# Optimization experiments

Measured on AMD Instinct MI355X. Metric: run time of the kernel, lower is better.

Reference implementation:

```python
"""Hybrid causal decoder trunk: 4 interleaved layers.

Layer i uses token mixer (i mod 2):
  even layers: multi-head latent attention (low-rank q and kv compression, decoupled rotary key)
  odd layers:  dilated sliding-window attention, three head groups with (window, dilation)
               pairs (128,1), (512,4), (2048,16), merged per position by softmax denominators.
Every layer: x += mixer(rmsnorm(x)); x += conv_ffn(rmsnorm(x)). Final rmsnorm.

Inputs:  x (BATCH, SEQ, D_MODEL) float32, positions (BATCH, SEQ) int32, plus weights.
Output:  (BATCH, SEQ, D_MODEL).
"""
import jax, jax.numpy as jnp
from jax import lax

D_MODEL = 2048
BATCH = 4
SEQ = 4096
DEPTH = 4

N_MIXERS = 2
N_MLA_LAYERS = (DEPTH + N_MIXERS - 1) // N_MIXERS
N_DIL_LAYERS = DEPTH // N_MIXERS

ROPE_THETA = 500000.0
NORM_EPS = 1e-6
ATTN_BLOCK = 128

MLA_HEADS = 16
MLA_Q_RANK = 512
MLA_KV_RANK = 512
MLA_NOPE = 128
MLA_ROPE = 64
MLA_V = 128

DIL_GROUPS = ((128, 1), (512, 4), (2048, 16))
DIL_HEADS = 16
DIL_HEAD_DIM = 128
DIL_ROT = DIL_HEAD_DIM // 4

FFN_HIDDEN = 5632
CONV_WIDTH = 3


def rms_norm(x, g):
    xf = x.astype(jnp.float32)
    y = xf * lax.rsqrt(jnp.mean(xf * xf, axis=-1, keepdims=True) + NORM_EPS)
    return (y * g.astype(jnp.float32)).astype(x.dtype)


def rope(x, positions):
    r = x.shape[-1]
    inv_freq = ROPE_THETA ** (-jnp.arange(0, r, 2, dtype=jnp.float32) / r)
    ang = positions.astype(jnp.float32)[..., None] * inv_freq
    cos = jnp.cos(ang)[:, :, None, :]
    sin = jnp.sin(ang)[:, :, None, :]
    xf = x.astype(jnp.float32)
    x1, x2 = xf[..., : r // 2], xf[..., r // 2:]
    out = jnp.concatenate([x1 * cos - x2 * sin, x2 * cos + x1 * sin], axis=-1)
    return out.astype(x.dtype)


def partial_rope(x, positions):
    return jnp.concatenate([rope(x[..., :DIL_ROT], positions), x[..., DIL_ROT:]], axis=-1)


def dense_causal_attention(q, k, v, scale):
    B, S, H, Dk = q.shape
    nb = S // ATTN_BLOCK
    qb = q.reshape(B, nb, ATTN_BLOCK, H, Dk).transpose(1, 0, 2, 3, 4)
    k_idx = jnp.arange(S)
    starts = jnp.arange(nb) * ATTN_BLOCK

    def one_block(args):
        q_blk, start = args
        s = jnp.einsum('bqhd,bkhd->bhqk', q_blk, k, preferred_element_type=jnp.float32) * scale
        q_idx = start + jnp.arange(ATTN_BLOCK)
        mask = k_idx[None, :] <= q_idx[:, None]
        s = jnp.where(mask, s, -jnp.inf)
        p = jax.nn.softmax(s, axis=-1).astype(v.dtype)
        return jnp.einsum('bhqk,bkhd->bqhd', p, v)

    out = lax.map(one_block, (qb, starts))
    return out.transpose(1, 0, 2, 3, 4).reshape(B, S, H, v.shape[-1])


def mla_mixer(h, positions, wq_a, q_norm, wq_b, wkv_a, kv_norm, wkv_b, wo):
    B, S, _ = h.shape
    q = (rms_norm(h @ wq_a, q_norm) @ wq_b).reshape(B, S, MLA_HEADS, MLA_NOPE + MLA_ROPE)
    q_nope, q_pe = q[..., :MLA_NOPE], rope(q[..., MLA_NOPE:], positions)
    kv_a = h @ wkv_a
    c_kv = kv_a[..., :MLA_KV_RANK]
    k_pe = rope(kv_a[..., None, MLA_KV_RANK:], positions)
    kv = (rms_norm(c_kv, kv_norm) @ wkv_b).reshape(B, S, MLA_HEADS, MLA_NOPE + MLA_V)
    k_nope, v = kv[..., :MLA_NOPE], kv[..., MLA_NOPE:]
    q_full = jnp.concatenate([q_nope, q_pe], axis=-1)
    k_full = jnp.concatenate(
        [k_nope, jnp.broadcast_to(k_pe, (B, S, MLA_HEADS, MLA_ROPE))], axis=-1)
    o = dense_causal_attention(q_full, k_full, v, (MLA_NOPE + MLA_ROPE) ** -0.5)
    return o.reshape(B, S, MLA_HEADS * MLA_V) @ wo


def dilated_group_attention(q, k, v, window, dilation, scale):
    """Causal dilated window: query t attends to t, t-d, t-2d, ..., t-window.
    Keys are gathered by stride (residue classes mod d), then a banded block
    window of span window//d is applied inside each residue class.
    Returns output (B, S, H, hd) and log softmax denominator (B, S, H)."""
    B, S, H, hd = q.shape
    span = window // dilation
    L = S // dilation
    nb = -(-L // ATTN_BLOCK)
    Lp = nb * ATTN_BLOCK
    Q = ATTN_BLOCK

    def to_residue(t):
        t = t.reshape(B, L, dilation, H, hd).transpose(0, 2, 1, 3, 4).reshape(B * dilation, L, H, hd)
        t = jnp.pad(t, ((0, 0), (0, Lp - L), (0, 0), (0, 0)))
        return t.reshape(B * dilation, nb, Q, H, hd)

    def with_prev(t):
        prev = jnp.pad(t[:, :-1], ((0, 0), (1, 0), (0, 0), (0, 0), (0, 0)))
        return jnp.concatenate([prev, t], axis=2)

    qr = to_residue(q)
    kb = with_prev(to_residue(k))
    vb = with_prev(to_residue(v))
    s = jnp.einsum('nbqhd,nbkhd->nbhqk', qr, kb, preferred_element_type=jnp.float32) * scale
    qi = jnp.arange(Q)[:, None]
    ki = jnp.arange(2 * Q)[None, :]
    dist = qi + Q - ki
    band = (dist >= 0) & (dist <= span)
    has_prev = (jnp.arange(nb) > 0)[:, None, None] | (ki >= Q)[None]
    mask = band[None] & has_prev
    s = jnp.where(mask[None, :, None], s, -jnp.inf)
    lse = jax.nn.logsumexp(s, axis=-1)
    p = jnp.exp(s - lse[..., None]).astype(v.dtype)
    o = jnp.einsum('nbhqk,nbkhd->nbqhd', p, vb)
    o = o.reshape(B * dilation, Lp, H, hd)[:, :L]
    o = o.reshape(B, dilation, L, H, hd).transpose(0, 2, 1, 3, 4).reshape(B, S, H, hd)
    lse = lse.transpose(0, 1, 3, 2).reshape(B * dilation, Lp, H)[:, :L]
    lse = lse.reshape(B, dilation, L, H).transpose(0, 2, 1, 3).reshape(B, S, H)
    return o, lse


def dilated_mixer(h, positions, w_in, wo):
    B, S, _ = h.shape
    G = len(DIL_GROUPS)
    qkv = (h @ w_in).reshape(B, S, G, 3, DIL_HEADS, DIL_HEAD_DIM)
    outs, lses = [], []
    for g, (window, dilation) in enumerate(DIL_GROUPS):
        q = partial_rope(qkv[:, :, g, 0], positions)
        k = partial_rope(qkv[:, :, g, 1], positions)
        v = qkv[:, :, g, 2]
        o, l = dilated_group_attention(q, k, v, window, dilation, DIL_HEAD_DIM ** -0.5)
        outs.append(o)
        lses.append(l)
    alpha = jax.nn.softmax(jnp.stack(lses), axis=0)
    o = jnp.einsum('gbsh,gbshd->bshd', alpha, jnp.stack(outs).astype(jnp.float32)).astype(h.dtype)
    return o.reshape(B, S, DIL_HEADS * DIL_HEAD_DIM) @ wo


def conv_ffn(h, w_up, conv_w, conv_b, w_down):
    S = h.shape[1]
    u = h @ w_up
    up = jnp.pad(u, ((0, 0), (CONV_WIDTH - 1, 0), (0, 0)))
    c = conv_b + up[:, 0:S] * conv_w[0]
    for j in range(1, CONV_WIDTH):
        c = c + up[:, j:j + S] * conv_w[j]
    gate, val = c[..., :FFN_HIDDEN], c[..., FFN_HIDDEN:]
    return (jax.nn.silu(gate) * val) @ w_down


def setup_inputs(seed: int = 0) -> dict:
    key = jax.random.key(seed)
    ks = iter(jax.random.split(key, 32))

    def w(shape, fan_in):
        return jax.random.normal(next(ks), shape, jnp.float32) * fan_in ** -0.5

    def gain(shape):
        return 1.0 + 0.01 * jax.random.normal(next(ks), shape, jnp.float32)

    NA, ND = N_MLA_LAYERS, N_DIL_LAYERS
    G = len(DIL_GROUPS)
    return {
        "x": jax.random.normal(next(ks), (BATCH, SEQ, D_MODEL), jnp.float32),
        "positions": jnp.broadcast_to(jnp.arange(SEQ, dtype=jnp.int32), (BATCH, SEQ)),
        "attn_norm": gain((DEPTH, D_MODEL)),
        "ffn_norm": gain((DEPTH, D_MODEL)),
        "final_norm": gain((D_MODEL,)),
        "mla_wq_a": w((NA, D_MODEL, MLA_Q_RANK), D_MODEL),
        "mla_q_norm": gain((NA, MLA_Q_RANK)),
        "mla_wq_b": w((NA, MLA_Q_RANK, MLA_HEADS * (MLA_NOPE + MLA_ROPE)), MLA_Q_RANK),
        "mla_wkv_a": w((NA, D_MODEL, MLA_KV_RANK + MLA_ROPE), D_MODEL),
        "mla_kv_norm": gain((NA, MLA_KV_RANK)),
        "mla_wkv_b": w((NA, MLA_KV_RANK, MLA_HEADS * (MLA_NOPE + MLA_V)), MLA_KV_RANK),
        "mla_wo": w((NA, MLA_HEADS * MLA_V, D_MODEL), MLA_HEADS * MLA_V),
        "dil_w_in": w((ND, D_MODEL, G * 3 * DIL_HEADS * DIL_HEAD_DIM), D_MODEL),
        "dil_wo": w((ND, DIL_HEADS * DIL_HEAD_DIM, D_MODEL), DIL_HEADS * DIL_HEAD_DIM),
        "ffn_w_up": w((DEPTH, D_MODEL, 2 * FFN_HIDDEN), D_MODEL),
        "ffn_conv_w": w((DEPTH, CONV_WIDTH, 2 * FFN_HIDDEN), CONV_WIDTH),
        "ffn_conv_b": 0.01 * jax.random.normal(next(ks), (DEPTH, 2 * FFN_HIDDEN), jnp.float32),
        "ffn_w_down": w((DEPTH, FFN_HIDDEN, D_MODEL), FFN_HIDDEN),
    }


def reference(x, positions, attn_norm, ffn_norm, final_norm,
              mla_wq_a, mla_q_norm, mla_wq_b, mla_wkv_a, mla_kv_norm, mla_wkv_b, mla_wo,
              dil_w_in, dil_wo,
              ffn_w_up, ffn_conv_w, ffn_conv_b, ffn_w_down):
    for i in range(DEPTH):
        h = rms_norm(x, attn_norm[i])
        j = i // N_MIXERS
        if i % N_MIXERS == 0:
            x = x + mla_mixer(h, positions, mla_wq_a[j], mla_q_norm[j], mla_wq_b[j],
                              mla_wkv_a[j], mla_kv_norm[j], mla_wkv_b[j], mla_wo[j])
        else:
            x = x + dilated_mixer(h, positions, dil_w_in[j], dil_wo[j])
        h = rms_norm(x, ffn_norm[i])
        x = x + conv_ffn(h, ffn_w_up[i], ffn_conv_w[i], ffn_conv_b[i], ffn_w_down[i])
    return rms_norm(x, final_norm)
```

## Files before the change

kernel.hip:

```cpp
#include <hip/hip_runtime.h>
#include <cstdio>
#include <cstdint>
#ifndef PROBE_DUP
#define PROBE_DUP 0
#endif
namespace pg8 {
#define PG8_LAS __attribute__((address_space(3)))
typedef unsigned short bf16_t;
typedef short bf16x8 __attribute__((ext_vector_type(8)));
typedef float f32x4 __attribute__((ext_vector_type(4)));
typedef unsigned u32x4 __attribute__((ext_vector_type(4)));
constexpr int BM = 256, BK = 64, HALF = 128, HTB = HALF * BK * 2  , STAGE_BYTES = 8 * HTB, NXCD = 8, WGM = 8;

__host__ __device__ __forceinline__ int lds_byte(int r, int c) { const int st = (r >> 4) * 2 + (c >> 5), rr = r & 15, cc = c & 31, ob = rr * 64 + cc * 2; return st * 1024 + (ob ^ (((ob >> 9) & 1) << 5)); }
__host__ __device__ __forceinline__ void stage_rc(int b, int& R, int& C) { const int st = b / 1024, sb = b % 1024, swz = sb ^ (((sb >> 9) & 1) << 5); R = (st >> 1) * 16 + swz / 64; C = (st & 1) * 32 + (swz % 64) / 2; }
__host__ __device__ __forceinline__ int perm32(int rho) { const int n = rho >> 4, i = rho & 15; return 8 * (i >> 2) + 4 * n + (i & 3); }

struct Unit { int pm, pn; };
struct Gemm { const bf16_t* A; const bf16_t* Bt; int M, N, K; };

struct StaticOrder {
    int nM, nN, nwg, G, c;
    __host__ __device__ void init(int M, int N, int G_, int c_) { nM = M / BM; nN = N / BM; nwg = nM * nN; G = G_; c = c_; }
    __host__ __device__ __forceinline__ bool next(int i, Unit& u) const {
// ... 81 lines not shown
#pragma unroll
            for (int ai = 0; ai < 2; ++ai) if (ai == 0 || wr == 0) { PG8_LAS float* b = xh + ((((ai == 0 ? wr : 2) * 4 + wc) * 2 + (fr - 14)) * 4 + fq) * 16;
#pragma unroll
                for (int bj = 0; bj < 2; ++bj)
#pragma unroll
                    for (int n = 0; n < 2; ++n) *(PG8_LAS f32x4*)(b + (bj * 2 + n) * 4) = acc[ai][bj][3][n]; }
            if (wr == 1) { float* hp = HALO + ((size_t)u.pm * 2 + (fr - 14)) * 11264 + ch0;
#pragma unroll
                for (int bj = 0; bj < 2; ++bj)
#pragma unroll
                    for (int n = 0; n < 2; ++n) *(f32x4*)(hp + bj * 5632 + n * 4) = acc[1][bj][3][n]; }
        }
        if (wr == 0) *(PG8_LAS f32x4*)(cwl + wc * 256 + (fq * 16 + fr) * 4) = wv;
        asm volatile("s_waitcnt lgkmcnt(0)" ::: "memory"); __builtin_amdgcn_s_barrier(); asm volatile("" ::: "memory");
        const bool fixtile = (u.pm & 15) != 0;
#pragma unroll
        for (int n = 0; n < 2; ++n) {
            const PG8_LAS float* cwb = cwl + wc * 32 + fq * 8 + n * 4;
#pragma unroll
            for (int ai = 0; ai < 2; ++ai)
#pragma unroll
                for (int m = 0; m < 4; ++m) {
                    f32x4 c[2];
#pragma unroll
                    for (int bj = 0; bj < 2; ++bj) {
                        f32x4 W[4];
#pragma unroll
                        for (int t = 0; t < 4; ++t) W[t] = *(const PG8_LAS f32x4*)(cwb + t * 256 + bj * 128);
                        f32x4 h1 = {0.f, 0.f, 0.f, 0.f}, h2 = {0.f, 0.f, 0.f, 0.f};
                        if (m == 0 && !(ai == 0 && wr == 0)) { const int slot = ai == 0 ? 0 : (wr == 0 ? 1 : 2); const PG8_LAS float* b = xh + (((slot * 4 + wc) * 2) * 4 + fq) * 16 + n * 4 + bj * 8;
                            h2 = *(const PG8_LAS f32x4*)b; h1 = *(const PG8_LAS f32x4*)(b + 64); }
#pragma unroll
                        for (int k = 0; k < 4; ++k) { const float cur = acc[ai][bj][m][n][k]; float x1, z;
                            if (m == 0) { x1 = h1[k]; z = fr == 0 ? h2[k] : h1[k]; }
                            else { const float p = acc[ai][bj][m > 0 ? m - 1 : 0][n][k]; x1 = PG8_DPP(0.f, p, 0x121); z = PG8_DPP(0.f, p, 0x122); }
                            const float t1 = PG8_DPP(x1, cur, 0x111), t2 = PG8_DPP(z, cur, 0x112);
                            c[bj][k] = W[3][k] + W[0][k] * t2 + W[1][k] * t1 + W[2][k] * cur; }
                        __builtin_amdgcn_sched_barrier(0);
                    }
                    const int row = u.pm * BM + ai * HALF + wr * 64 + m * 16 + fr;
                    if (ai == 0 && m == 0 && wr == 0 && fixtile && fr < 2) {
                        float* fp = FIX + ((size_t)u.pm * 2 + fr) * 11264 + ch0 + n * 4;
                        *(f32x4*)fp = c[0]; *(f32x4*)(fp + 5632) = c[1];
                    } else {
                        f32x4 a;
#pragma unroll
                        for (int k = 0; k < 4; ++k) { const float g = c[0][k]; a[k] = g * __builtin_amdgcn_rcpf(1.0f + __builtin_amdgcn_exp2f(-1.4426950408889634f * g)) * c[1][k]; }
                        u32x2 w; w.x = cvt_pk_bf16(a[0], a[1]); w.y = cvt_pk_bf16(a[2], a[3]);
                        *(u32x2*)(ACT + (size_t)row * 5632 + ch0 + n * 4) = w;
                    }
                    asm volatile("" ::: "memory"); __builtin_amdgcn_sched_barrier(0);
                }
        }
    }
};
struct EpiQMla {
    PG8_NOPRE
    static constexpr bool PERM = true, AFTER_DRAIN = false;
    bf16_t* Q; const float* cosT; const float* sinT;
    __device__ __forceinline__ void operator()(const f32x4 (&acc)[2][2][4][2], const Unit& u, int wr, int wc, int fr, int fq, int ui) const {
        const int row0 = u.pm * BM + wr * 64 + fr;
        if (u.pn < 8) {
            const int col0 = u.pn * BM + wc * 32 + 8 * fq;
#pragma unroll
            for (int ai = 0; ai < 2; ++ai)
#pragma unroll
                for (int m = 0; m < 4; ++m) { bf16_t* rowp = Q + (size_t)(row0 + ai * HALF + m * 16) * 3072 + col0;
#pragma unroll
                    for (int bj = 0; bj < 2; ++bj) *(u32x4*)(rowp + bj * HALF) = pack8bf(acc[ai][bj][m][0], acc[ai][bj][m][1]); }
        } else {
            const int head = 4 * (u.pn - 8) + wc, i0 = 8 * fq;
#pragma unroll
            for (int ai = 0; ai < 2; ++ai)
#pragma unroll
                for (int m = 0; m < 4; ++m) { const int row = row0 + ai * HALF + m * 16;
                    const f32x4 c0 = *(const f32x4*)(cosT + (size_t)row * 32 + i0), c1 = *(const f32x4*)(cosT + (size_t)row * 32 + i0 + 4);
                    const f32x4 s0 = *(const f32x4*)(sinT + (size_t)row * 32 + i0), s1 = *(const f32x4*)(sinT + (size_t)row * 32 + i0 + 4);
                    const f32x4 x1a = acc[ai][0][m][0], x1b = acc[ai][0][m][1], x2a = acc[ai][1][m][0], x2b = acc[ai][1][m][1];
                    const f32x4 y1a = x1a * c0 - x2a * s0, y1b = x1b * c1 - x2b * s1, y2a = x2a * c0 + x1a * s0, y2b = x2b * c1 + x1b * s1;
                    bf16_t* dst = Q + (size_t)row * 3072 + 2048 + head * 64 + i0;
                    *(u32x4*)dst = pack8bf(y1a, y1b); *(u32x4*)(dst + 32) = pack8bf(y2a, y2b); }
        }
    }
};
struct EpiQkvDil {
    PG8_NOPRE
    static constexpr bool PERM = true, AFTER_DRAIN = false;
    bf16_t* O; const float* cosT; const float* sinT;
    __device__ __forceinline__ void operator()(const f32x4 (&acc)[2][2][4][2], const Unit& u, int wr, int wc, int fr, int fq, int ui) const {
        const int row0 = u.pm * BM + wr * 64 + fr;
        const int g = u.pn / 24, rem = u.pn - g * 24, t = rem >> 3, T = rem & 7, sh = 2 * g;
        const size_t plane = ((size_t)(g * 3 + t) * 16 + 2 * T) * 4;
        if (t == 2 || wc != 0) {
            const int dim0 = wc * 32 + 8 * fq;
#pragma unroll
            for (int ai = 0; ai < 2; ++ai)
#pragma unroll
                for (int m = 0; m < 4; ++m) { const int row = row0 + ai * HALF + m * 16, b = row >> 12, s = row & 4095, sp = ((s & ((1 << sh) - 1)) << (12 - sh)) + (s >> sh);
#pragma unroll
                    for (int bj = 0; bj < 2; ++bj) *(u32x4*)(O + ((plane + bj * 4 + b) * 4096 + sp) * 128 + dim0) = pack8bf(acc[ai][bj][m][0], acc[ai][bj][m][1]); }
        } else {
            const int hh = fq >> 1, i0 = 8 * (fq & 1);
#pragma unroll
            for (int ai = 0; ai < 2; ++ai)
#pragma unroll
                for (int m = 0; m < 4; ++m) { const int row = row0 + ai * HALF + m * 16, b = row >> 12, s = row & 4095, sp = ((s & ((1 << sh) - 1)) << (12 - sh)) + (s >> sh);
// ... 430 lines not shown
    if (threadIdx.x == 0) {
        __attribute__((address_space(1))) unsigned* barg_ = (__attribute__((address_space(1))) unsigned*)b.bar; unsigned bx_ = b.x;
        asm volatile("" : "+s"(barg_), "+s"(bx_)); unsigned* bar = (unsigned*)barg_;
        __builtin_amdgcn_s_waitcnt(0);
        unsigned nloc = b.st[0], nx = b.st[1];
        if (nloc == 0u) { xcd_barrier_complete(bar, bx_, nloc, nx); b.st[0] = nloc; b.st[1] = nx; }
        const unsigned old = xb_add(&bar[XB_XSUB(bx_)], 1u);
        const unsigned gen = old / nloc;
        if (old + 1u == (gen + 1u) * nloc) {
            __builtin_amdgcn_fence(__ATOMIC_RELEASE, "agent");
            asm volatile("s_waitcnt vmcnt(0)" ::: "memory");
            const unsigned og = xb_add(&bar[XB_TOP], 1u);
            const unsigned tg = og / nx;
            if (og + 1u == (tg + 1u) * nx) xb_add(&bar[XB_TOPGEN], 1u);
            else XB_SPIN(xb_ld(&bar[XB_TOPGEN]) == tg, bar);
            __builtin_amdgcn_fence(__ATOMIC_ACQUIRE, "agent");
            xb_add(&bar[XB_XGEN(bx_)], 1u);
            asm volatile("s_waitcnt vmcnt(0)" ::: "memory");
        } else {
            XB_SPIN(xb_ld(&bar[XB_XGEN(bx_)]) == gen, bar);
            __builtin_amdgcn_fence(__ATOMIC_ACQUIRE, "agent");
            asm volatile("s_waitcnt vmcnt(0)" ::: "memory");
        }
    }
    __syncthreads();
}


__device__ __forceinline__ const void* karg(int k) {
    const __attribute__((address_space(4))) char* kp = (const __attribute__((address_space(4))) char*)__builtin_amdgcn_kernarg_segment_ptr();
    asm volatile("" : "+s"(kp));
    return *(const void* const __attribute__((address_space(4)))*)(kp + 8 * k);
}
#define LANE_IDS() int tid_ = threadIdx.x; asm volatile("" : "+v"(tid_)); const int tid = tid_, lane = tid & 63, wave = __builtin_amdgcn_readfirstlane(tid >> 6); (void)tid; (void)lane; (void)wave
struct Frame {
    LAS unsigned char* lds;
    volatile LAS unsigned* MISC;
    gu32* ctl;
    int vcu, G;
    float* out; unsigned char* wsb;
};
#define SWZ_XOR(v, m) __uint_as_float((unsigned)__builtin_amdgcn_ds_swizzle((int)__float_as_uint(v), (((m) << 10) | 0x1f)))
__device__ __forceinline__ float xor32(float v) { auto rr = __builtin_amdgcn_permlane32_swap(__float_as_uint(v), __float_as_uint(v), false, false); return __uint_as_float((threadIdx.x & 32) ? rr[0] : rr[1]); }
__device__ __forceinline__ float xor1(float v) { return __uint_as_float((unsigned)__builtin_amdgcn_update_dpp(0, (int)__float_as_uint(v), 0xB1, 0xF, 0xF, true)); }
__device__ __forceinline__ float wave_sum(float v) {
    v += SWZ_XOR(v, 1); v += SWZ_XOR(v, 2); v += SWZ_XOR(v, 4); v += SWZ_XOR(v, 8); v += SWZ_XOR(v, 16);
    auto rr = __builtin_amdgcn_permlane32_swap(__float_as_uint(v), __float_as_uint(v), false, false);
    return __uint_as_float(rr[0]) + __uint_as_float(rr[1]);
}
__device__ __forceinline__ float dot4(const f32x4 a) { return (a.x * a.x + a.y * a.y) + (a.z * a.z + a.w * a.w); }

template <int KIND> __device__ __forceinline__ int dest_row(int n) {
    if constexpr (KIND == 0) return n;
    else if constexpr (KIND == 4) { const int v = n >= FF, c = v ? n - FF : n; return 256 * (c >> 7) + 128 * v + (c & 127); }
    else if constexpr (KIND == 1) {
        const int h = n / 192, d = n - h * 192;
        if (d < 128) return h * 128 + d;
        const int i = d - 128, t = h >> 2, hh = h & 3;
        return 2048 + 256 * t + 32 * hh + (i < 32 ? i : 128 + (i - 32));
    } else {
        const int g = n / 6144, r = n - g * 6144, t = r >> 11, r2 = r & 2047, h = r2 >> 7, d = r2 & 127;
        if (t == 2) return n;
        const int T = h >> 1, hh = h & 1;
        const int tc = d < 16 ? 16 * hh + d : (d < 32 ? 128 + 16 * hh + (d - 16) : hh * 128 + d);
        return g * 6144 + t * 2048 + T * 256 + tc;
    }
}
template <int KIND> __device__ __forceinline__ void p0_transpose_item(const float* W, int K, int N, bf16* WT, int row_off, LAS float* scr, int item, int lane) {
    const int nblk = N / 32, kb = item / nblk, nb = item - kb * nblk, k0 = 64 * kb, n0 = 32 * nb;
#pragma unroll 8
    for (int i = 0; i < 32; ++i) { const int kk = 2 * i + (lane >> 5); scr[kk * 33 + (lane & 31)] = W[(size_t)(k0 + kk) * N + n0 + (lane & 31)]; }
    LDS_WAIT(); asm volatile("" ::: "memory");
    const int c = lane & 7;
#pragma unroll
    for (int j = 0; j < 4; ++j) { const int n = (lane >> 3) + 8 * j; const LAS float* s = scr + (8 * c) * 33 + n;
        v4u o; o.x = pk2(s[0 * 33], s[1 * 33]); o.y = pk2(s[2 * 33], s[3 * 33]); o.z = pk2(s[4 * 33], s[5 * 33]); o.w = pk2(s[6 * 33], s[7 * 33]);
        *(GAS v4u*)(WT + (size_t)(row_off + dest_row<KIND>(n0 + n)) * K + k0 + 8 * c) = o; }
    LDS_WAIT(); asm volatile("" ::: "memory");
}
__device__ const double kRopeRev[32] = {
    0.15915494309189535, 0.10561541722123227, 0.0700865215877985, 0.046509502471476706, 0.03086376340470123, 0.020481231595318977, 0.013591370636193905, 0.009019250376164549,
    0.005985185712713705, 0.00397177664679776, 0.002635675898667414, 0.001749037788521446, 0.001160663641240061, 0.0007702178288757531, 0.0005111175045375439, 0.00033917820861925017,
    0.00022507907903927653, 0.00014936275542995963, 9.911730936901935e-05, 6.577436917438735e-05, 4.364795279280289e-05, 2.8964835496204437e-05, 1.9221100684944863e-05, 1.2755146204410543e-05,
    8.464330808241401e-06, 5.616940400618127e-06, 3.727408601915352e-06, 2.473512961630074e-06, 1.6414262627950345e-06, 1.0892524995776498e-06, 7.228293068832865e-07, 4.796704226907546e-07};

__device__ __forceinline__ void norm_rows_bf16(Frame& F, const float* src, const float* gain, bf16* dst) {
    LANE_IDS();
    const int gw = F.vcu * NWAVES + wave, NGW = F.G * NWAVES;
    f32x4 g[8];
#pragma unroll
    for (int j = 0; j < 8; ++j) g[j] = *(const f32x4*)(gain + 4 * lane + 256 * j);
    for (int m = gw; m < M; m += NGW) {
        const GAS f32x4* xr = (const GAS f32x4*)(src + (size_t)m * DM) + lane;
        f32x4 v[8]; float s = 0.f;
#pragma unroll
        for (int j = 0; j < 8; ++j) { v[j] = xr[64 * j]; s += dot4(v[j]); }
        const float r = 1.0f / sqrtf(wave_sum(s) * (1.0f / DM) + EPS);
        GAS v2u* o8 = (GAS v2u*)(dst + (size_t)m * DM) + lane;
#pragma unroll
        for (int j = 0; j < 8; ++j) { const f32x4 y = (v[j] * r) * g[j]; v2u w; w.x = pk2(y.x, y.y); w.y = pk2(y.z, y.w); o8[64 * j] = w; }
    }
}
__device__ __forceinline__ void norm_rows_f32_inplace(Frame& F, float* x, const float* gain) {
    LANE_IDS();
    const int gw = F.vcu * NWAVES + wave, NGW = F.G * NWAVES;
    f32x4 g[8];
#pragma unroll
    for (int j = 0; j < 8; ++j) g[j] = *(const f32x4*)(gain + 4 * lane + 256 * j);
    for (int m = gw; m < M; m += NGW) {
        GAS f32x4* xr = (GAS f32x4*)(x + (size_t)m * DM) + lane;
        f32x4 v[8]; float s = 0.f;
#pragma unroll
        for (int j = 0; j < 8; ++j) { v[j] = xr[64 * j]; s += dot4(v[j]); }
        const float r = 1.0f / sqrtf(wave_sum(s) * (1.0f / DM) + EPS);
#pragma unroll
        for (int j = 0; j < 8; ++j) xr[64 * j] = (v[j] * r) * g[j];
    }
}

__device__ __forceinline__ void p0_prologue(Frame& F) {
    LANE_IDS();
    LAS float* scr = (LAS float*)(F.lds + RING_OFF + wave * 16384);
    const int gw = F.vcu * NWAVES + wave, NGW = F.G * NWAVES;
    unsigned char* ws = F.wsb;
    constexpr int I0 = 32 * 16, I1 = 32 * 18, I2 = 8 * 96, I3 = 8 * 128, I4 = 32 * 64, I5 = 32 * 576, I6 = 32 * 64, I7 = 32 * 352, I8 = 88 * 64;
    constexpr int NITEMS = 2 * (I0 + I1 + I2 + I3 + I4 + I5 + I6) + 4 * (I7 + I8);
    for (int it = gw; it < NITEMS; it += NGW) {
        int r = it;
        if (r < 2 * I5) { const int l = r / I5; p0_transpose_item<2>((const float*)karg(12) + (size_t)l * DM * NDIL, DM, NDIL, (bf16*)(ws + WS_WDIL + l * WDIL_STRIDE + WDIL_IN), 0, scr, r - l * I5, lane); continue; } r -= 2 * I5;
        if (r < 4 * I7) { const int l = r / I7; p0_transpose_item<4>((const float*)karg(14) + (size_t)l * DM * NUP, DM, NUP, (bf16*)(ws + WS_WFFN + l * WFFN_STRIDE + WFFN_UP), 0, scr, r - l * I7, lane); continue; } r -= 4 * I7;
        if (r < 4 * I8) { const int l = r / I8; p0_transpose_item<0>((const float*)karg(17) + (size_t)l * FF * DM, FF, DM, (bf16*)(ws + WS_WFFN + l * WFFN_STRIDE + WFFN_DOWN), 0, scr, r - l * I8, lane); continue; } r -= 4 * I8;
        if (r < 2 * I6) { const int l = r / I6; p0_transpose_item<0>((const float*)karg(13) + (size_t)l * DM * DM, DM, DM, (bf16*)(ws + WS_WDIL + l * WDIL_STRIDE + WDIL_WO), 0, scr, r - l * I6, lane); continue; } r -= 2 * I6;
        if (r < 2 * I4) { const int l = r / I4; p0_transpose_item<0>((const float*)karg(11) + (size_t)l * DM * DM, DM, DM, (bf16*)(ws + WS_WMLA + l * WMLA_STRIDE + WMLA_WO), 0, scr, r - l * I4, lane); continue; } r -= 2 * I4;
        if (r < 2 * I3) { const int l = r / I3; p0_transpose_item<0>((const float*)karg(10) + (size_t)l * 512 * NKVB, 512, NKVB, (bf16*)(ws + WS_WMLA + l * WMLA_STRIDE + WMLA_KVB), 0, scr, r - l * I3, lane); continue; } r -= 2 * I3;
        if (r < 2 * I2) { const int l = r / I2; p0_transpose_item<1>((const float*)karg(7) + (size_t)l * 512 * NQB, 512, NQB, (bf16*)(ws + WS_WMLA + l * WMLA_STRIDE + WMLA_QB), 0, scr, r - l * I2, lane); continue; } r -= 2 * I2;
        if (r < 2 * I1) { const int l = r / I1; p0_transpose_item<0>((const float*)karg(8) + (size_t)l * DM * 576, DM, 576, (bf16*)(ws + WS_WMLA + l * WMLA_STRIDE + WMLA_QKVA), 512, scr, r - l * I1, lane); continue; } r -= 2 * I1;
        { const int l = r / I0; p0_transpose_item<0>((const float*)karg(5) + (size_t)l * DM * 512, DM, 512, (bf16*)(ws + WS_WMLA + l * WMLA_STRIDE + WMLA_QKVA), 0, scr, r - l * I0, lane); }
    }
    const int gt = F.vcu * (NWAVES * 64) + tid, NGT = F.G * NWAVES * 64;
    for (int i = gt; i < 2 * 192 * DM / 8; i += NGT) { const int l = i / (192 * DM / 8), e = i - l * (192 * DM / 8);
        *((GAS v4u*)(ws + WS_WMLA + l * WMLA_STRIDE + WMLA_QKVA + (size_t)1088 * DM * 2) + e) = (v4u){0u, 0u, 0u, 0u}; }
    const int* pos = (const int*)karg(1);
    for (int i = gt; i < M * 32; i += NGT) { const int row = i >> 5, k = i & 31;
        const double rev = (double)pos[row] * kRopeRev[k]; const float fr = (float)(rev - __builtin_rint(rev));
        const float c = __builtin_amdgcn_cosf(fr), s = __builtin_amdgcn_sinf(fr);
        ((float*)(ws + WS_COSM))[i] = c; ((float*)(ws + WS_SINM))[i] = s;
        if ((k & 1) == 0) { ((float*)(ws + WS_COSD))[row * 16 + (k >> 1)] = c; ((float*)(ws + WS_SIND))[row * 16 + (k >> 1)] = s; } }
    norm_rows_bf16(F, (const float*)karg(0), (const float*)karg(2), (bf16*)(ws + WS_H));
}

__device__ __forceinline__ void mla_mid(Frame& F, int j) {
    LANE_IDS();
    const int gw = F.vcu * NWAVES + wave, NGW = F.G * NWAVES;
    unsigned char* ws = F.wsb;
    const float* qkva = (const float*)(ws + WS_S + S_QKVA);
    bf16* QN = (bf16*)(ws + WS_S + S_QN); bf16* CK = (bf16*)(ws + WS_S + S_CKVN); bf16* KPE = (bf16*)(ws + WS_S + S_KPE);
    const float* gq = (const float*)karg(6) + j * 512; const float* gk = (const float*)karg(9) + j * 512;
    const float* cosM = (const float*)(ws + WS_COSM); const float* sinM = (const float*)(ws + WS_SINM);
    f32x4 g1[2], g2[2];
#pragma unroll
    for (int t = 0; t < 2; ++t) { g1[t] = *(const f32x4*)(gq + 4 * lane + 256 * t); g2[t] = *(const f32x4*)(gk + 4 * lane + 256 * t); }
    for (int m = gw; m < M; m += NGW) {
        const float* row = qkva + (size_t)m * NQKVA;
        f32x4 a[2], c[2];
#pragma unroll
        for (int t = 0; t < 2; ++t) { a[t] = *(const GAS f32x4*)(row + 4 * lane + 256 * t); c[t] = *(const GAS f32x4*)(row + 512 + 4 * lane + 256 * t); }
        const float kp = row[1024 + lane];
        const float cs = cosM[(size_t)m * 32 + (lane & 31)], sn = sinM[(size_t)m * 32 + (lane & 31)];
        const float ra = 1.0f / sqrtf(wave_sum(dot4(a[0]) + dot4(a[1])) * (1.0f / 512) + EPS);
        const float rc = 1.0f / sqrtf(wave_sum(dot4(c[0]) + dot4(c[1])) * (1.0f / 512) + EPS);
#pragma unroll
        for (int t = 0; t < 2; ++t) { const f32x4 y = (a[t] * ra) * g1[t], z = (c[t] * rc) * g2[t]; v2u w;
            w.x = pk2(y.x, y.y); w.y = pk2(y.z, y.w); *((GAS v2u*)(QN + (size_t)m * 512 + 256 * t) + lane) = w;
            w.x = pk2(z.x, z.y); w.y = pk2(z.z, z.w); *((GAS v2u*)(CK + (size_t)m * 512 + 256 * t) + lane) = w; }
        const float pp = xor32(kp);
        const float ro = lane < 32 ? kp * cs - pp * sn : kp * cs + pp * sn;
        const float rn = xor1(ro);
        if ((lane & 1) == 0) *(GAS unsigned*)(KPE + (size_t)m * 64 + lane) = pk2(ro, rn);
    }
}

__device__ __forceinline__ void ffn_conv(Frame& F, int layer) {
    LANE_IDS();
    const int gw = F.vcu * NWAVES + wave, NGW = F.G * NWAVES;
    unsigned char* ws = F.wsb;
    const bf16* U = (const bf16*)(ws + WS_S + S_U); bf16* ACT = (bf16*)(ws + WS_S + S_ACT);
    const float* cw = (const float*)karg(15) + (size_t)layer * 3 * NUP; const float* cb = (const float*)karg(16) + (size_t)layer * NUP;
    constexpr int NSTRIP = M / 32, NCW = FF / 512, NIT = NSTRIP * NCW;
    for (int it = gw; it < NIT; it += NGW) {
        const int strip = it / NCW, cwv = it - strip * NCW, c0 = cwv * 512 + lane * 8, t0 = strip * 32;
        float wg[3][8], wv[3][8], bg[8], bv[8];
#pragma unroll
        for (int k = 0; k < 3; ++k)
#pragma unroll
            for (int e = 0; e < 8; e += 4) { const f32x4 a = *(const f32x4*)(cw + (size_t)k * NUP + c0 + e), b = *(const f32x4*)(cw + (size_t)k * NUP + FF + c0 + e);
                wg[k][e] = a.x; wg[k][e + 1] = a.y; wg[k][e + 2] = a.z; wg[k][e + 3] = a.w; wv[k][e] = b.x; wv[k][e + 1] = b.y; wv[k][e + 2] = b.z; wv[k][e + 3] = b.w; }
#pragma unroll
        for (int e = 0; e < 8; e += 4) { const f32x4 a = *(const f32x4*)(cb + c0 + e), b = *(const f32x4*)(cb + FF + c0 + e);
            bg[e] = a.x; bg[e + 1] = a.y; bg[e + 2] = a.z; bg[e + 3] = a.w; bv[e] = b.x; bv[e + 1] = b.y; bv[e + 2] = b.z; bv[e + 3] = b.w; }
        float g2[8], g1[8], v2[8], v1[8];
        if ((t0 & (SEQ - 1)) == 0) {
#pragma unroll
            for (int e = 0; e < 8; ++e) { g2[e] = 0.f; g1[e] = 0.f; v2[e] = 0.f; v1[e] = 0.f; }
        } else {
            const v4u a2 = *(const GAS v4u*)(U + (size_t)(t0 - 2) * NUP + c0), a1 = *(const GAS v4u*)(U + (size_t)(t0 - 1) * NUP + c0);
            const v4u b2 = *(const GAS v4u*)(U + (size_t)(t0 - 2) * NUP + FF + c0), b1 = *(const GAS v4u*)(U + (size_t)(t0 - 1) * NUP + FF + c0);
#pragma unroll
            for (int q = 0; q < 4; ++q) { g2[2 * q] = bf_lo(a2[q]); g2[2 * q + 1] = bf_hi(a2[q]); g1[2 * q] = bf_lo(a1[q]); g1[2 * q + 1] = bf_hi(a1[q]);
                                          v2[2 * q] = bf_lo(b2[q]); v2[2 * q + 1] = bf_hi(b2[q]); v1[2 * q] = bf_lo(b1[q]); v1[2 * q + 1] = bf_hi(b1[q]); }
        }
#pragma unroll 4
        for (int r = 0; r < 32; ++r) {
            const v4u a0 = *(const GAS v4u*)(U + (size_t)(t0 + r) * NUP + c0), b0 = *(const GAS v4u*)(U + (size_t)(t0 + r) * NUP + FF + c0);
            float g0[8], v0[8], o[8];
#pragma unroll
            for (int q = 0; q < 4; ++q) { g0[2 * q] = bf_lo(a0[q]); g0[2 * q + 1] = bf_hi(a0[q]); v0[2 * q] = bf_lo(b0[q]); v0[2 * q + 1] = bf_hi(b0[q]); }
#pragma unroll
            for (int e = 0; e < 8; ++e) {
                const float gt_ = bg[e] + wg[0][e] * g2[e] + wg[1][e] * g1[e] + wg[2][e] * g0[e];
                const float vl = bv[e] + wv[0][e] * v2[e] + wv[1][e] * v1[e] + wv[2][e] * v0[e];
                o[e] = gt_ / (1.0f + __expf(-gt_)) * vl;
                g2[e] = g1[e]; g1[e] = g0[e]; v2[e] = v1[e]; v1[e] = v0[e]; }
            v4u w; w.x = pk2(o[0], o[1]); w.y = pk2(o[2], o[3]); w.z = pk2(o[4], o[5]); w.w = pk2(o[6], o[7]);
            *(GAS v4u*)(ACT + (size_t)(t0 + r) * FF + c0) = w;
        }
    }
}

__device__ __forceinline__ void dil_merge(Frame& F) {
    LANE_IDS();
    const int gw = F.vcu * NWAVES + wave, NGW = F.G * NWAVES;
    unsigned char* ws = F.wsb;
    const bf16* OG = (const bf16*)(ws + WS_S + S_OG); const float* LSE = (const float*)(ws + WS_S + S_LSE); bf16* AO = (bf16*)(ws + WS_S + S_AO_DIL);
    for (int m = gw; m < M; m += NGW) {
        const int b = m >> 12, s = m & (SEQ - 1);
        const size_t sp0 = s, sp1 = (size_t)(s & 3) * (SEQ / 4) + (s >> 2), sp2 = (size_t)(s & 15) * (SEQ / 16) + (s >> 4);
#pragma unroll
        for (int j = 0; j < 4; ++j) { const int col = 8 * lane + 512 * j, head = col >> 7, dim = col & 127;
            const size_t r0 = ((size_t)(0 * 16 + head) * BATCH + b) * SEQ + sp0, r1 = ((size_t)(1 * 16 + head) * BATCH + b) * SEQ + sp1, r2 = ((size_t)(2 * 16 + head) * BATCH + b) * SEQ + sp2;
            const float l0 = LSE[r0], l1 = LSE[r1], l2 = LSE[r2];
            const float mx = fmaxf(l0, fmaxf(l1, l2)); float e0 = __expf(l0 - mx), e1 = __expf(l1 - mx), e2 = __expf(l2 - mx);
            const float inv = 1.0f / (e0 + e1 + e2); e0 *= inv; e1 *= inv; e2 *= inv;
            const v4u a = *(const GAS v4u*)(OG + r0 * 128 + dim), bb = *(const GAS v4u*)(OG + r1 * 128 + dim), c = *(const GAS v4u*)(OG + r2 * 128 + dim);
            v4u w;
#pragma unroll
            for (int q = 0; q < 4; ++q) w[q] = pk2(e0 * bf_lo(a[q]) + e1 * bf_lo(bb[q]) + e2 * bf_lo(c[q]), e0 * bf_hi(a[q]) + e1 * bf_hi(bb[q]) + e2 * bf_hi(c[q]));
            *(GAS v4u*)(AO + (size_t)m * DM + col) = w; }
    }
}

__device__ __forceinline__ void ffn_fixup(Frame& F, int layer, int pm) {
    LANE_IDS();
    if ((pm & 15) == 0) return;
    unsigned char* ws = F.wsb;
    const float* HALO = (const float*)(ws + WS_HALO); const float* FIX = (const float*)(ws + WS_FIX); bf16* ACT = (bf16*)(ws + WS_S + S_ACT);
    const float* cw = (const float*)karg(15) + (size_t)layer * 3 * NUP;
    for (int idx = tid; idx < 2 * (FF / 8); idx += NWAVES * 64) { const int rs = idx / (FF / 8), ch = (idx - rs * (FF / 8)) * 8;
        float o[8];
#pragma unroll
        for (int e = 0; e < 8; e += 4) {
            f32x4 cg = *(const GAS f32x4*)(FIX + ((size_t)pm * 2 + rs) * NUP + ch + e), cv = *(const GAS f32x4*)(FIX + ((size_t)pm * 2 + rs) * NUP + FF + ch + e);
            const f32x4 u1g = *(const GAS f32x4*)(HALO + ((size_t)(pm - 1) * 2 + 1) * NUP + ch + e), u1v = *(const GAS f32x4*)(HALO + ((size_t)(pm - 1) * 2 + 1) * NUP + FF + ch + e);
            const f32x4 u2g = *(const GAS f32x4*)(HALO + ((size_t)(pm - 1) * 2 + 0) * NUP + ch + e), u2v = *(const GAS f32x4*)(HALO + ((size_t)(pm - 1) * 2 + 0) * NUP + FF + ch + e);
            const f32x4 w0g = *(const f32x4*)(cw + ch + e), w0v = *(const f32x4*)(cw + FF + ch + e), w1g = *(const f32x4*)(cw + NUP + ch + e), w1v = *(const f32x4*)(cw + NUP + FF + ch + e);
            if (rs == 0) { cg = cg + w1g * u1g + w0g * u2g; cv = cv + w1v * u1v + w0v * u2v; } else { cg = cg + w0g * u1g; cv = cv + w0v * u1v; }
#pragma unroll
            for (int k = 0; k < 4; ++k) o[e + k] = cg[k] * __builtin_amdgcn_rcpf(1.0f + __builtin_amdgcn_exp2f(-1.4426950408889634f * cg[k])) * cv[k]; }
        v4u w; w.x = pk2(o[0], o[1]); w.y = pk2(o[2], o[3]); w.z = pk2(o[4], o[5]); w.w = pk2(o[6], o[7]);
        *(GAS v4u*)(ACT + ((size_t)pm * 256 + rs) * FF + ch) = w; }
}

struct MlaRef {
    const bf16* Q; const bf16* KV; const bf16* KPE; bf16* AO; int vcu;
    __device__ __forceinline__ att::BlockRef operator()(int i) const {
        const int I = vcu + 256 * (i >> 1), bh = I >> 3, x = I & 7, qb = (i & 1) ? 15 - x : x, b = bh >> 4, h = bh & 15;
        const size_t row0 = (size_t)b * SEQ + (size_t)qb * 256;
        att::BlockRef r; r.Q = Q + row0 * NQB + h * 128; r.Qpe = Q + row0 * NQB + 2048 + h * 64;
        r.K = KV + (size_t)b * SEQ * NKVB + h * 256; r.V = r.K + 128; r.Kpe = KPE + (size_t)b * SEQ * 64;
        r.O = AO + row0 * DM + h * 128; r.Lse = nullptr; r.P0 = qb * 256; return r;
    }
};
struct DilRef {
    const bf16* QKV; bf16* OG; float* LSE; int vcu, g;
    __device__ __forceinline__ att::BlockRef operator()(int i) const {
        const int I = vcu + 256 * i, sh = 2 * g, d = 1 << sh, nqbs = 4 - sh;
        const int seq = I >> nqbs, qb = I & ((1 << nqbs) - 1), h = seq & 15, br = seq >> 4, rr = br & (d - 1), b = br >> sh;
        const size_t sp0 = (size_t)rr * (SEQ >> sh), spq = sp0 + (size_t)qb * 256;
        const size_t hb = ((size_t)(g * 3) * 16 + h) * BATCH + b, tstep = (size_t)16 * BATCH * SEQ * 128;
        att::BlockRef r; r.Q = QKV + (hb * SEQ + spq) * 128; r.Qpe = nullptr; r.Kpe = nullptr;
        r.K = QKV + tstep + (hb * SEQ + sp0) * 128; r.V = r.K + tstep;
        const size_t ob = ((size_t)g * 16 + h) * BATCH + b;
        r.O = OG + (ob * SEQ + spq) * 128; r.Lse = LSE + ob * SEQ + spq; r.P0 = qb * 256; return r;
    }
};
template <bool PE, bool SK, bool LSE, bool EARLY, class RefFn>
__device__ __forceinline__ void attn_run(char* lds, const att::Prm& P, int n, const RefFn& ref) {
    att::BlockRef cur = ref(0); att::Seam<PE> S;
    att::swa_prime<PE>(cur, P, lds, S);
    for (int i = 0;; ++i) {
        const bool last = i + 1 >= n;
        const att::BlockRef nxt = last ? cur : ref(i + 1);
        att::swa_block<PE, SK, LSE, EARLY>(cur, nxt, P, lds, S);
        if (last) break;
        cur = nxt;
    }
}

struct Args { const void* in[18]; float* out; unsigned char* ws; };
__global__ void __launch_bounds__(NWAVES * 64, 2) fwd_kernel(Args args) {
    extern __shared__ __attribute__((aligned(16))) unsigned char lds[];
    Frame F;
    F.lds = (LAS unsigned char*)lds;
    F.MISC = (volatile LAS unsigned*)(F.lds + MISC_OFF);
    F.G = gridDim.x; { const int bx = blockIdx.x; F.vcu = (F.G % 8 == 0) ? (bx % 8) * (F.G / 8) + bx / 8 : bx; }
        F.out = args.out; F.wsb = args.ws;
    F.ctl = (gu32*)(args.ws + WS_CTL);
#define ws F.wsb
#define RELAUNDER() asm volatile("" : "+s"(F.vcu), "+s"(F.wsb), "+s"(F.out))
    for (int u = threadIdx.x; u < (LDS_BYTES - LDSCTL_OFF) / 4; u += NWAVES * 64) ((LAS unsigned*)(F.lds + LDSCTL_OFF))[u] = 0u;
    __syncthreads();
    XcdBarrier bar = xcd_barrier_post((unsigned*)(F.ctl + CW_BAR), F.MISC + 8);
#if PROBE_DUP & 1024
#define GRID_BAR() do { xcd_barrier(bar); xcd_barrier(bar); } while (0)
#else
#define GRID_BAR() xcd_barrier(bar)
#endif
    typedef pg8::StaticOrder SO;
#define GEMMR(EpiT, Aptr, Bptr, N_, K_, Eobj, REP_) do { pg8::Gemm g_{(const bf16*)(Aptr), (const bf16*)(Bptr), M, (N_), (K_)}; SO S_; S_.init(M, (N_), F.G, (int)blockIdx.x); \
        pg8::gemm_phase<EpiT, SO, true, true, REP_>(F.lds + RING_OFF, g_, S_, (Eobj)); } while (0)
#define GEMM(EpiT, Aptr, Bptr, N_, K_, Eobj) GEMMR(EpiT, Aptr, Bptr, N_, K_, Eobj, 1)

    bf16* H = (bf16*)(ws + WS_H);
    const float* cosM = (const float*)(ws + WS_COSM); const float* sinM = (const float*)(ws + WS_SINM);
    const float* cosD = (const float*)(ws + WS_COSD); const float* sinD = (const float*)(ws + WS_SIND);

    p0_prologue(F);
#if PROBE_DUP & 64
    p0_prologue(F);
#endif
    GRID_BAR();

    for (int j = 0; j < 2; ++j) {
        {
            RELAUNDER();
            const unsigned char* wl = ws + WS_WMLA + j * WMLA_STRIDE;
            float* QKVA = (float*)(ws + WS_S + S_QKVA); bf16* QN = (bf16*)(ws + WS_S + S_QN); bf16* CK = (bf16*)(ws + WS_S + S_CKVN); bf16* KPE = (bf16*)(ws + WS_S + S_KPE);
            bf16* Q = (bf16*)(ws + WS_S + S_Q); bf16* KV = (bf16*)(ws + WS_S + S_KV); bf16* AO = (bf16*)(ws + WS_S + S_AO_MLA);
            if (j > 0) {
#if PROBE_DUP & 32
            norm_rows_bf16(F, F.out, (const float*)karg(2) + (2 * j) * DM, H);
#endif
            norm_rows_bf16(F, F.out, (const float*)karg(2) + (2 * j) * DM, H); GRID_BAR(); }
            { pg8::EpiF32Store E{QKVA, NQKVA}; GEMM(pg8::EpiF32Store, H, wl + WMLA_QKVA, NQKVA, DM, E); }
            GRID_BAR();
            mla_mid(F, j);
#if PROBE_DUP & 32
            mla_mid(F, j);
#endif
            GRID_BAR();
            { pg8::EpiQMla E{Q, cosM, sinM}; GEMM(pg8::EpiQMla, QN, wl + WMLA_QB, NQB, 512, E); }
            { pg8::EpiBf16Plain E{KV, NKVB}; GEMM(pg8::EpiBf16Plain, CK, wl + WMLA_KVB, NKVB, 512, E); }
            GRID_BAR();
            RELAUNDER();
            { att::Prm P{NQB, NKVB, DM, NQB, 64, 0, SEQ, SEQ, 0.07216878364870322f};
              MlaRef R{Q, KV, KPE, AO, F.vcu};
              attn_run<true, false, false, false>((char*)lds + RING_OFF, P, 4, R);
#if PROBE_DUP & 1
              attn_run<true, false, false, false>((char*)lds + RING_OFF, P, 4, R);
#endif
            }
            GRID_BAR();
#if PROBE_DUP & 128
            { pg8::EpiRes E{(const float*)F.out, (float*)(ws + WS_S + S_KV), DM}; GEMM(pg8::EpiRes, AO, wl + WMLA_WO, DM, DM, E); }
#endif
            { pg8::EpiRes E{j == 0 ? (const float*)karg(0) : (const float*)F.out, F.out, DM}; GEMM(pg8::EpiRes, AO, wl + WMLA_WO, DM, DM, E); }
            GRID_BAR();
        }
        {
            RELAUNDER();
            const int layer = 2 * j; const unsigned char* wl = ws + WS_WFFN + layer * WFFN_STRIDE;
            bf16* ACT = (bf16*)(ws + WS_S + S_ACT);

#if PROBE_DUP & 32
            norm_rows_bf16(F, F.out, (const float*)karg(3) + layer * DM, H);
#endif
            norm_rows_bf16(F, F.out, (const float*)karg(3) + layer * DM, H); GRID_BAR();
            { pg8::EpiUpConv E{ACT, (float*)(ws + WS_HALO), (float*)(ws + WS_FIX), (const float*)karg(15) + (size_t)layer * 3 * NUP, (const float*)karg(16) + (size_t)layer * NUP,
                               (PG8_LAS float*)(F.lds + XH_OFF), (PG8_LAS float*)(F.lds + CWL_OFF)};
              GEMM(pg8::EpiUpConv, H, wl + WFFN_UP, NUP, DM, E);
#if PROBE_DUP & 4
              GEMM(pg8::EpiUpConv, H, wl + WFFN_UP, NUP, DM, E);
#endif
            }
            GRID_BAR();
            { SO S_; S_.init(M, DM, F.G, (int)blockIdx.x); pg8::Unit u_; for (int i = 0; S_.next(i, u_); ++i) ffn_fixup(F, layer, u_.pm);
              asm volatile("s_waitcnt vmcnt(0)" ::: "memory"); __syncthreads(); }
#if PROBE_DUP & 256
            { pg8::EpiRes E{F.out, (float*)(ws + WS_S + S_U), DM}; GEMM(pg8::EpiRes, ACT, wl + WFFN_DOWN, DM, FF, E); }
#endif
            { pg8::EpiRes E{F.out, F.out, DM}; GEMM(pg8::EpiRes, ACT, wl + WFFN_DOWN, DM, FF, E); }
            GRID_BAR();
        }
        {
            RELAUNDER();
            const unsigned char* wl = ws + WS_WDIL + j * WDIL_STRIDE;
            bf16* QKV = (bf16*)(ws + WS_S + S_QKV); bf16* OG = (bf16*)(ws + WS_S + S_OG); float* LSE = (float*)(ws + WS_S + S_LSE); bf16* AO = (bf16*)(ws + WS_S + S_AO_DIL);

#if PROBE_DUP & 32
            norm_rows_bf16(F, F.out, (const float*)karg(2) + (2 * j + 1) * DM, H);
#endif
            norm_rows_bf16(F, F.out, (const float*)karg(2) + (2 * j + 1) * DM, H); GRID_BAR();
            { pg8::EpiQkvDil E{QKV, cosD, sinD}; GEMM(pg8::EpiQkvDil, H, wl + WDIL_IN, NDIL, DM, E);
#if PROBE_DUP & 8
              GEMM(pg8::EpiQkvDil, H, wl + WDIL_IN, NDIL, DM, E);
#endif
            }
            GRID_BAR();
// ... 77 lines not shown
```

Before: 9.486 ms.

## Split MLA KV into head-major K/V buffers and fuse rotary key into GEMM epilogue

After: 9.434 ms. About the same (-0.6%).

```diff
diff --git a/kernel.hip b/kernel.hip
--- a/kernel.hip
+++ b/kernel.hip
@@ -157,6 +157,44 @@
                     asm volatile("" ::: "memory"); __builtin_amdgcn_sched_barrier(0);
                 }
         }
+    }
+};
+struct EpiKpe {
+    PG8_NOPRE
+    static constexpr bool PERM = true, AFTER_DRAIN = false;
+    bf16_t* KPE; const float* cosT; const float* sinT;
+    __device__ __forceinline__ void operator()(const f32x4 (&acc)[2][2][4][2], const Unit& u, int wr, int wc, int fr, int fq, int ui) const {
+        if (wc != 0) return;
+        const int row0 = u.pm * BM + wr * 64 + fr, i0 = 8 * fq;
+#pragma unroll
+        for (int ai = 0; ai < 2; ++ai)
+#pragma unroll
+            for (int m = 0; m < 4; ++m) { const int row = row0 + ai * HALF + m * 16;
+                const f32x4 c0 = *(const f32x4*)(cosT + (size_t)row * 32 + i0), c1 = *(const f32x4*)(cosT + (size_t)row * 32 + i0 + 4);
+                const f32x4 s0 = *(const f32x4*)(sinT + (size_t)row * 32 + i0), s1 = *(const f32x4*)(sinT + (size_t)row * 32 + i0 + 4);
+                const f32x4 x1a = acc[ai][0][m][0], x1b = acc[ai][0][m][1], x2a = acc[ai][1][m][0], x2b = acc[ai][1][m][1];
+                const f32x4 y1a = x1a * c0 - x2a * s0, y1b = x1b * c1 - x2b * s1, y2a = x2a * c0 + x1a * s0, y2b = x2b * c1 + x1b * s1;
+                bf16_t* dst = KPE + (size_t)row * 64 + i0;
+                *(u32x4*)dst = pack8bf(y1a, y1b); *(u32x4*)(dst + 32) = pack8bf(y2a, y2b); }
+    }
+};
+struct OneUnit { int pm, pn;
+    __device__ __forceinline__ bool next(int i, Unit& u) const { if (i) return false; u.pm = pm; u.pn = pn; return true; }
+    __device__ __forceinline__ void a_ready(const Unit&) const {}
+    __device__ __forceinline__ void done(const Unit&) const {}
+};
+struct EpiKvMla {
+    PG8_NOPRE
+    static constexpr bool PERM = true, AFTER_DRAIN = false;
+    bf16_t* KH; bf16_t* VH;
+    __device__ __forceinline__ void operator()(const f32x4 (&acc)[2][2][4][2], const Unit& u, int wr, int wc, int fr, int fq, int ui) const {
+        const int row0 = u.pm * BM + wr * 64 + fr, dim0 = wc * 32 + 8 * fq;
+#pragma unroll
+        for (int ai = 0; ai < 2; ++ai)
+#pragma unroll
+            for (int m = 0; m < 4; ++m) { const int row = row0 + ai * HALF + m * 16, b = row >> 12, s = row & 4095;
+                const size_t o = (((size_t)b * 16 + u.pn) * 4096 + s) * 128 + dim0;
+                *(u32x4*)(KH + o) = pack8bf(acc[ai][0][m][0], acc[ai][0][m][1]); *(u32x4*)(VH + o) = pack8bf(acc[ai][1][m][0], acc[ai][1][m][1]); }
     }
 };
 struct EpiQMla {
@@ -693,6 +731,7 @@
 
 template <int KIND> __device__ __forceinline__ int dest_row(int n) {
     if constexpr (KIND == 0) return n;
+    else if constexpr (KIND == 3) return n < 544 ? n : n + 96;
     else if constexpr (KIND == 4) { const int v = n >= FF, c = v ? n - FF : n; return 256 * (c >> 7) + 128 * v + (c & 127); }
     else if constexpr (KIND == 1) {
         const int h = n / 192, d = n - h * 192;
@@ -775,12 +814,12 @@
         if (r < 2 * I4) { const int l = r / I4; p0_transpose_item<0>((const float*)karg(11) + (size_t)l * DM * DM, DM, DM, (bf16*)(ws + WS_WMLA + l * WMLA_STRIDE + WMLA_WO), 0, scr, r - l * I4, lane); continue; } r -= 2 * I4;
         if (r < 2 * I3) { const int l = r / I3; p0_transpose_item<0>((const float*)karg(10) + (size_t)l * 512 * NKVB, 512, NKVB, (bf16*)(ws + WS_WMLA + l * WMLA_STRIDE + WMLA_KVB), 0, scr, r - l * I3, lane); continue; } r -= 2 * I3;
         if (r < 2 * I2) { const int l = r / I2; p0_transpose_item<1>((const float*)karg(7) + (size_t)l * 512 * NQB, 512, NQB, (bf16*)(ws + WS_WMLA + l * WMLA_STRIDE + WMLA_QB), 0, scr, r - l * I2, lane); continue; } r -= 2 * I2;
-        if (r < 2 * I1) { const int l = r / I1; p0_transpose_item<0>((const float*)karg(8) + (size_t)l * DM * 576, DM, 576, (bf16*)(ws + WS_WMLA + l * WMLA_STRIDE + WMLA_QKVA), 512, scr, r - l * I1, lane); continue; } r -= 2 * I1;
+        if (r < 2 * I1) { const int l = r / I1; p0_transpose_item<3>((const float*)karg(8) + (size_t)l * DM * 576, DM, 576, (bf16*)(ws + WS_WMLA + l * WMLA_STRIDE + WMLA_QKVA), 512, scr, r - l * I1, lane); continue; } r -= 2 * I1;
         { const int l = r / I0; p0_transpose_item<0>((const float*)karg(5) + (size_t)l * DM * 512, DM, 512, (bf16*)(ws + WS_WMLA + l * WMLA_STRIDE + WMLA_QKVA), 0, scr, r - l * I0, lane); }
     }
     const int gt = F.vcu * (NWAVES * 64) + tid, NGT = F.G * NWAVES * 64;
-    for (int i = gt; i < 2 * 192 * DM / 8; i += NGT) { const int l = i / (192 * DM / 8), e = i - l * (192 * DM / 8);
-        *((GAS v4u*)(ws + WS_WMLA + l * WMLA_STRIDE + WMLA_QKVA + (size_t)1088 * DM * 2) + e) = (v4u){0u, 0u, 0u, 0u}; }
+    for (int i = gt; i < 2 * 192 * DM / 8; i += NGT) { const int l = i / (192 * DM / 8), e = i - l * (192 * DM / 8), rr = e / (DM / 8), cc = e - rr * (DM / 8), row = rr < 96 ? 1056 + rr : 1184 + (rr - 96);
+        *((GAS v4u*)(ws + WS_WMLA + l * WMLA_STRIDE + WMLA_QKVA + (size_t)row * DM * 2) + cc) = (v4u){0u, 0u, 0u, 0u}; }
     const int* pos = (const int*)karg(1);
     for (int i = gt; i < M * 32; i += NGT) { const int row = i >> 5, k = i & 31;
         const double rev = (double)pos[row] * kRopeRev[k]; const float fr = (float)(rev - __builtin_rint(rev));
@@ -792,12 +831,11 @@
 
 __device__ __forceinline__ void mla_mid(Frame& F, int j) {
     LANE_IDS();
-    const int gw = F.vcu * NWAVES + wave, NGW = F.G * NWAVES;
+    const int gw = ((int)blockIdx.x - 64) * NWAVES + wave, NGW = (F.G - 64) * NWAVES;
     unsigned char* ws = F.wsb;
     const float* qkva = (const float*)(ws + WS_S + S_QKVA);
-    bf16* QN = (bf16*)(ws + WS_S + S_QN); bf16* CK = (bf16*)(ws + WS_S + S_CKVN); bf16* KPE = (bf16*)(ws + WS_S + S_KPE);
+    bf16* QN = (bf16*)(ws + WS_S + S_QN); bf16* CK = (bf16*)(ws + WS_S + S_CKVN);
     const float* gq = (const float*)karg(6) + j * 512; const float* gk = (const float*)karg(9) + j * 512;
-    const float* cosM = (const float*)(ws + WS_COSM); const float* sinM = (const float*)(ws + WS_SINM);
     f32x4 g1[2], g2[2];
 #pragma unroll
     for (int t = 0; t < 2; ++t) { g1[t] = *(const f32x4*)(gq + 4 * lane + 256 * t); g2[t] = *(const f32x4*)(gk + 4 * lane + 256 * t); }
@@ -806,18 +844,12 @@
         f32x4 a[2], c[2];
 #pragma unroll
         for (int t = 0; t < 2; ++t) { a[t] = *(const GAS f32x4*)(row + 4 * lane + 256 * t); c[t] = *(const GAS f32x4*)(row + 512 + 4 * lane + 256 * t); }
-        const float kp = row[1024 + lane];
-        const float cs = cosM[(size_t)m * 32 + (lane & 31)], sn = sinM[(size_t)m * 32 + (lane & 31)];
         const float ra = 1.0f / sqrtf(wave_sum(dot4(a[0]) + dot4(a[1])) * (1.0f / 512) + EPS);
         const float rc = 1.0f / sqrtf(wave_sum(dot4(c[0]) + dot4(c[1])) * (1.0f / 512) + EPS);
 #pragma unroll
         for (int t = 0; t < 2; ++t) { const f32x4 y = (a[t] * ra) * g1[t], z = (c[t] * rc) * g2[t]; v2u w;
             w.x = pk2(y.x, y.y); w.y = pk2(y.z, y.w); *((GAS v2u*)(QN + (size_t)m * 512 + 256 * t) + lane) = w;
             w.x = pk2(z.x, z.y); w.y = pk2(z.z, z.w); *((GAS v2u*)(CK + (size_t)m * 512 + 256 * t) + lane) = w; }
-        const float pp = xor32(kp);
-        const float ro = lane < 32 ? kp * cs - pp * sn : kp * cs + pp * sn;
-        const float rn = xor1(ro);
-        if ((lane & 1) == 0) *(GAS unsigned*)(KPE + (size_t)m * 64 + lane) = pk2(ro, rn);
     }
 }
 
@@ -917,7 +949,7 @@
         const int I = vcu + 256 * (i >> 1), bh = I >> 3, x = I & 7, qb = (i & 1) ? 15 - x : x, b = bh >> 4, h = bh & 15;
         const size_t row0 = (size_t)b * SEQ + (size_t)qb * 256;
         att::BlockRef r; r.Q = Q + row0 * NQB + h * 128; r.Qpe = Q + row0 * NQB + 2048 + h * 64;
-        r.K = KV + (size_t)b * SEQ * NKVB + h * 256; r.V = r.K + 128; r.Kpe = KPE + (size_t)b * SEQ * 64;
+        r.K = KV + (size_t)bh * SEQ * 128; r.V = r.K + (size_t)M * DM; r.Kpe = KPE + (size_t)b * SEQ * 64;
         r.O = AO + row0 * DM + h * 128; r.Lse = nullptr; r.P0 = qb * 256; return r;
     }
 };
@@ -992,18 +1024,22 @@
             norm_rows_bf16(F, F.out, (const float*)karg(2) + (2 * j) * DM, H);
 #endif
             norm_rows_bf16(F, F.out, (const float*)karg(2) + (2 * j) * DM, H); GRID_BAR(); }
-            { pg8::EpiF32Store E{QKVA, NQKVA}; GEMM(pg8::EpiF32Store, H, wl + WMLA_QKVA, NQKVA, DM, E); }
-            GRID_BAR();
-            mla_mid(F, j);
-#if PROBE_DUP & 32
-            mla_mid(F, j);
-#endif
+            { pg8::EpiF32Store E{QKVA, NQKVA}; GEMM(pg8::EpiF32Store, H, wl + WMLA_QKVA, 1024, DM, E); }
+            GRID_BAR();
+            if (blockIdx.x < 64) {
+                pg8::Gemm g_{(const bf16*)H, (const bf16*)(wl + WMLA_QKVA), M, NQKVA, DM}; pg8::OneUnit S_{(int)blockIdx.x, 4}; pg8::EpiKpe E{KPE, cosM, sinM};
+                pg8::gemm_phase<pg8::EpiKpe, pg8::OneUnit, true, true>(F.lds + RING_OFF, g_, S_, E);
+            } else mla_mid(F, j);
             GRID_BAR();
             { pg8::EpiQMla E{Q, cosM, sinM}; GEMM(pg8::EpiQMla, QN, wl + WMLA_QB, NQB, 512, E); }
-            { pg8::EpiBf16Plain E{KV, NKVB}; GEMM(pg8::EpiBf16Plain, CK, wl + WMLA_KVB, NKVB, 512, E); }
+            { pg8::EpiKvMla E{KV, KV + (size_t)M * DM}; GEMM(pg8::EpiKvMla, CK, wl + WMLA_KVB, NKVB, 512, E); }
+#if PROBE_DUP & 2048
+            { pg8::EpiQMla E{Q, cosM, sinM}; GEMM(pg8::EpiQMla, QN, wl + WMLA_QB, NQB, 512, E); }
+            { pg8::EpiKvMla E{KV, KV + (size_t)M * DM}; GEMM(pg8::EpiKvMla, CK, wl + WMLA_KVB, NKVB, 512, E); }
+#endif
             GRID_BAR();
             RELAUNDER();
-            { att::Prm P{NQB, NKVB, DM, NQB, 64, 0, SEQ, SEQ, 0.07216878364870322f};
+            { att::Prm P{NQB, 128, DM, NQB, 64, 0, SEQ, SEQ, 0.07216878364870322f};
               MlaRef R{Q, KV, KPE, AO, F.vcu};
               attn_run<true, false, false, false>((char*)lds + RING_OFF, P, 4, R);
 #if PROBE_DUP & 1
```
